# Performance work log

Measured on AMD Instinct MI355X. Metric: run time of the kernel, lower is better.

Reference implementation:

```python
"""Two layers of a chunk-causal hybrid streaming-encoder trunk.

Each layer (all sub-layers pre-RMSNorm + adaLN shift/scale/gate from c):
  x += 0.5 * gate1 * SwiGLU_1(mod(norm(x)))                 (macaron half-step FFN)
  x += gate2 * W_out( sum_n sigmoid(g_n(h)) * P_n(branch_n(h)) ),  h = mod(norm(x))
       branch A: chunked attention, own chunk + 8 previous chunks, per-head
                 learned bias indexed by clipped relative distance, QK-norm
       branch B: multi-scale trailing-window average pooling minus token,
                 per-group linear map, per-channel scale
       branch C: forgetting attention (FoX): per-head forget gates, cumulative
                 log-forget bias on logits, frame-causal, QK-norm
  x += 0.5 * gate3 * SwiGLU_2(mod(norm(x)))                 (macaron half-step FFN)

Inputs: x (BATCH, SEQ, D_MODEL) f32, c (BATCH, D_MODEL) f32, per-layer stacked weights.
Output: (BATCH, SEQ, D_MODEL).
"""
import jax, jax.numpy as jnp
from jax import lax
import numpy as np

D_MODEL = 1024
BATCH = 2
SEQ = 8192
DEPTH = 2

CHUNK = 64
LEFT_CHUNKS = 8
BAND = (LEFT_CHUNKS + 1) * CHUNK
HEAD_DIM = 64
N_HEADS_A = 8
N_HEADS_C = 8
WIDTH_A = N_HEADS_A * HEAD_DIM
WIDTH_C = N_HEADS_C * HEAD_DIM
POOL_WINDOWS = (2, 4, 8, 16)
N_POOL_GROUPS = 4
POOL_GROUP_DIM = 128
WIDTH_B = N_POOL_GROUPS * POOL_GROUP_DIM
REL_CLIP = 128
N_REL = 2 * REL_CLIP + 1
N_BRANCHES = 3
D_FF = 2816
Q_BLOCK = 128
N_MOD = 9
EPS = 1e-6
NEG_INF = -1e30

SPLIT_SIZES = (WIDTH_A, WIDTH_A, WIDTH_A, WIDTH_B, WIDTH_C, WIDTH_C, WIDTH_C, N_HEADS_C, N_BRANCHES * D_MODEL)
D_IN = sum(SPLIT_SIZES)
SPLIT_POINTS = tuple(int(p) for p in np.cumsum(SPLIT_SIZES)[:-1])


def rms_norm(x, gain):
    xf = x.astype(jnp.float32)
    y = xf * lax.rsqrt(jnp.mean(xf * xf, axis=-1, keepdims=True) + EPS)
    return (y * gain.astype(jnp.float32)).astype(x.dtype)


def modulate(h, shift, scale):
    return h * (1 + scale[:, None, :]) + shift[:, None, :]


def swiglu(h, w_gate, w_up, w_down):
    return (jax.nn.silu(h @ w_gate) * (h @ w_up)) @ w_down


def chunked_relpos_attention(q, k, v, gq, gk, rel_bias):
    B, S, H, dh = q.shape
    nc = S // CHUNK
    qf = rms_norm(q, gq).astype(jnp.float32) * (dh ** -0.5)
    kf = rms_norm(k, gk).astype(jnp.float32)
    qc = qf.reshape(B, nc, CHUNK, H, dh)
    pad = ((0, 0), (LEFT_CHUNKS * CHUNK, 0), (0, 0), (0, 0))
    kp = jnp.pad(kf, pad).reshape(B, nc + LEFT_CHUNKS, CHUNK, H, dh)
    vp = jnp.pad(v, pad).reshape(B, nc + LEFT_CHUNKS, CHUNK, H, dh)
    band_idx = np.arange(nc)[:, None] + np.arange(LEFT_CHUNKS + 1)[None, :]
    kb = kp[:, band_idx].reshape(B, nc, BAND, H, dh)
    vb = vp[:, band_idx].reshape(B, nc, BAND, H, dh)
    logits = jnp.einsum('bnqhd,bnkhd->bhnqk', qc, kb)
    rel = np.arange(CHUNK)[:, None] + LEFT_CHUNKS * CHUNK - np.arange(BAND)[None, :]
    rel_idx = np.clip(rel, -REL_CLIP, REL_CLIP) + REL_CLIP
    bias = rel_bias[:, rel_idx].astype(jnp.float32)
    valid = np.repeat(band_idx >= LEFT_CHUNKS, CHUNK, axis=1)
    logits = jnp.where(valid[None, None, :, None, :], logits + bias[None, :, None], NEG_INF)
    p = jax.nn.softmax(logits, axis=-1).astype(v.dtype)
    out = jnp.einsum('bhnqk,bnkhd->bnqhd', p, vb)
    return out.reshape(B, S, H * dh)


def multiscale_pool(u, w_pool, pool_scale):
    B, S, _ = u.shape
    uf = u.astype(jnp.float32)
    cs = jnp.concatenate([jnp.zeros((B, 1, WIDTH_B), jnp.float32), jnp.cumsum(uf, axis=1)], axis=1)
    t = jnp.arange(S, dtype=jnp.float32)
    diffs = []
    for g, w in enumerate(POOL_WINDOWS):
        sl = slice(g * POOL_GROUP_DIM, (g + 1) * POOL_GROUP_DIM)
        csg = cs[:, :, sl]
        upper = csg[:, 1:]
        lower = jnp.pad(csg[:, :S + 1 - w], ((0, 0), (w - 1, 0), (0, 0)))
        count = jnp.minimum(t + 1, float(w))[None, :, None]
        diffs.append((upper - lower) / count - uf[:, :, sl])
    d = jnp.stack(diffs, axis=2).astype(u.dtype)
    y = jnp.einsum('bsgc,gce->bsge', d, w_pool).reshape(B, S, WIDTH_B)
    return y * pool_scale


def forgetting_attention(q, k, v, gq, gk, f_logit):
    B, S, H, dh = q.shape
    qf = rms_norm(q, gq).astype(jnp.float32) * (dh ** -0.5)
    kf = rms_norm(k, gk).astype(jnp.float32)
    cum_logf = jnp.cumsum(jax.nn.log_sigmoid(f_logit.astype(jnp.float32)), axis=1)
    cum_k = cum_logf.transpose(0, 2, 1)
    kpos = jnp.arange(S)

    def block(i):
        start = i * Q_BLOCK
        qb = lax.dynamic_slice_in_dim(qf, start, Q_BLOCK, axis=1)
        cq = lax.dynamic_slice_in_dim(cum_k, start, Q_BLOCK, axis=2)
        logits = jnp.einsum('bqhd,bkhd->bhqk', qb, kf) + (cq[..., None] - cum_k[:, :, None, :])
        qpos = start + jnp.arange(Q_BLOCK)
        mask = kpos[None, :] <= qpos[:, None]
        logits = jnp.where(mask[None, None], logits, NEG_INF)
        p = jax.nn.softmax(logits, axis=-1).astype(v.dtype)
        return jnp.einsum('bhqk,bkhd->bqhd', p, v)

    out = lax.map(block, jnp.arange(S // Q_BLOCK))
    return out.transpose(1, 0, 2, 3, 4).reshape(B, S, H * dh)


def hybrid_mixer(h, w_in, qk_gain, rel_bias, forget_bias, w_pool, pool_scale, w_branch, w_out):
    B, S, _ = h.shape
    proj = h @ w_in
    qa, ka, va, ub, qc, kc, vc, f_lin, g_lin = jnp.split(proj, SPLIT_POINTS, axis=-1)
    ha = lambda t: t.reshape(B, S, N_HEADS_A, HEAD_DIM)
    hc = lambda t: t.reshape(B, S, N_HEADS_C, HEAD_DIM)
    ya = chunked_relpos_attention(ha(qa), ha(ka), ha(va), qk_gain[0], qk_gain[1], rel_bias)
    yb = multiscale_pool(ub, w_pool, pool_scale)
    yc = forgetting_attention(hc(qc), hc(kc), hc(vc), qk_gain[2], qk_gain[3], f_lin + forget_bias)
    ys = jnp.stack([ya, yb, yc], axis=2)
    branch = jnp.einsum('bsnw,nwd->bsnd', ys, w_branch)
    gates = jax.nn.sigmoid(g_lin.reshape(B, S, N_BRANCHES, D_MODEL))
    merged = jnp.sum(gates * branch, axis=2)
    return merged @ w_out


def setup_inputs(seed: int = 0) -> dict:
    key = jax.random.key(seed)
    ks = jax.random.split(key, 18)
    nrm = lambda k, shape, s: jax.random.normal(k, shape, jnp.float32) * s
    return {
        "x": nrm(ks[0], (BATCH, SEQ, D_MODEL), 1.0),
        "c": nrm(ks[1], (BATCH, D_MODEL), 1.0),
        "w_ada": nrm(ks[2], (DEPTH, D_MODEL, N_MOD * D_MODEL), 0.5 * D_MODEL ** -0.5),
        "b_ada": nrm(ks[3], (DEPTH, N_MOD * D_MODEL), 0.02),
        "norm_gain": 1.0 + nrm(ks[4], (DEPTH, 3, D_MODEL), 0.05),
        "ffn_w_gate": nrm(ks[5], (DEPTH, 2, D_MODEL, D_FF), D_MODEL ** -0.5),
        "ffn_w_up": nrm(ks[6], (DEPTH, 2, D_MODEL, D_FF), D_MODEL ** -0.5),
        "ffn_w_down": nrm(ks[7], (DEPTH, 2, D_FF, D_MODEL), D_FF ** -0.5),
        "w_in": nrm(ks[8], (DEPTH, D_MODEL, D_IN), D_MODEL ** -0.5),
        "qk_gain": 1.0 + nrm(ks[9], (DEPTH, 4, HEAD_DIM), 0.05),
        "rel_bias": nrm(ks[10], (DEPTH, N_HEADS_A, N_REL), 0.5),
        "forget_bias": 1.0 + 3.0 * jax.random.uniform(ks[11], (DEPTH, N_HEADS_C), jnp.float32),
        "w_pool": nrm(ks[12], (DEPTH, N_POOL_GROUPS, POOL_GROUP_DIM, POOL_GROUP_DIM), POOL_GROUP_DIM ** -0.5),
        "pool_scale": 1.0 + nrm(ks[13], (DEPTH, WIDTH_B), 0.05),
        "w_branch": nrm(ks[14], (DEPTH, N_BRANCHES, WIDTH_A, D_MODEL), WIDTH_A ** -0.5),
        "w_out": nrm(ks[15], (DEPTH, D_MODEL, D_MODEL), D_MODEL ** -0.5),
    }


def reference(x, c, w_ada, b_ada, norm_gain, ffn_w_gate, ffn_w_up, ffn_w_down, w_in, qk_gain,
              rel_bias, forget_bias, w_pool, pool_scale, w_branch, w_out):
    B = x.shape[0]
    c_act = jax.nn.silu(c)
    for l in range(DEPTH):
        mod = (c_act @ w_ada[l] + b_ada[l]).reshape(B, N_MOD, D_MODEL)
        h = modulate(rms_norm(x, norm_gain[l, 0]), mod[:, 0], mod[:, 1])
        x = x + 0.5 * mod[:, 2][:, None, :] * swiglu(h, ffn_w_gate[l, 0], ffn_w_up[l, 0], ffn_w_down[l, 0])
        h = modulate(rms_norm(x, norm_gain[l, 1]), mod[:, 3], mod[:, 4])
        x = x + mod[:, 5][:, None, :] * hybrid_mixer(h, w_in[l], qk_gain[l], rel_bias[l], forget_bias[l],
                                                      w_pool[l], pool_scale[l], w_branch[l], w_out[l])
        h = modulate(rms_norm(x, norm_gain[l, 2]), mod[:, 6], mod[:, 7])
        x = x + 0.5 * mod[:, 8][:, None, :] * swiglu(h, ffn_w_gate[l, 1], ffn_w_up[l, 1], ffn_w_down[l, 1])
    return x
```

## Files before the change

### kernel.hip

```cpp
#include <hip/hip_runtime.h>
#include <hip/hip_cooperative_groups.h>
#include <hip/hip_bf16.h>
#include <cstdio>
#include <cstdint>
#include <cmath>
namespace cg = cooperative_groups;

namespace pg8 {
#define PG8_LAS __attribute__((address_space(3)))
typedef unsigned short bf16_t;
typedef short bf16x8 __attribute__((ext_vector_type(8)));
typedef float f32x4 __attribute__((ext_vector_type(4)));
typedef unsigned u32x4 __attribute__((ext_vector_type(4)));
constexpr int BM = 256, BK = 64, HALF = 128, HTB = HALF * BK * 2  , STAGE_BYTES = 8 * HTB, NXCD = 8, WGM = 8;

__host__ __device__ __forceinline__ int lds_byte(int r, int c) { const int st = (r >> 4) * 2 + (c >> 5), rr = r & 15, cc = c & 31, ob = rr * 64 + cc * 2; return st * 1024 + (ob ^ (((ob >> 9) & 1) << 5)); }
__host__ __device__ __forceinline__ void stage_rc(int b, int& R, int& C) { const int st = b / 1024, sb = b % 1024, swz = sb ^ (((sb >> 9) & 1) << 5); R = (st >> 1) * 16 + swz / 64; C = (st & 1) * 32 + (swz % 64) / 2; }
__host__ __device__ __forceinline__ int perm32(int rho) { const int n = rho >> 4, i = rho & 15; return 8 * (i >> 2) + 4 * n + (i & 3); }

struct Unit { int pm, pn, roff, nai; };
struct Gemm { const bf16_t* A; const bf16_t* Bt; int M, N, K; int a_tiles; size_t a_stride; };

struct StaticOrder {
    static constexpr bool KEEP = false;
// ... 336 lines not shown
typedef float f32x4a __attribute__((ext_vector_type(4)));
template<int MODE> __device__ __forceinline__ void hook(f32x16&p0,f32x16&p1,int t,int NT,int qrel,int hi,lds_fptr tab,int dbase,int ibase){
  if(MODE==0){
    const lds_fptr tb=tab+64*t+4*hi;
    #pragma unroll
    for(int g=0;g<4;++g){ const f32x4a a=*(const __attribute__((address_space(3))) f32x4a*)(tb+8*g); const f32x4a c=*(const __attribute__((address_space(3))) f32x4a*)(tb+32+8*g);
      p0[4*g+0]+=a.x;p0[4*g+1]+=a.y;p0[4*g+2]+=a.z;p0[4*g+3]+=a.w; p1[4*g+0]+=c.x;p1[4*g+1]+=c.y;p1[4*g+2]+=c.z;p1[4*g+3]+=c.w; }
    const int jb=t-(NT-4); if(jb>=0)cmask(p0,p1,jb,qrel,hi);
  } else {
    const int delta=dbase-t;
    if(delta<0||delta>8){
      #pragma unroll
      for(int r=0;r<16;++r){p0[r]=NEGBIG;p1[r]=NEGBIG;}
    } else if(delta>=3){ const float cf=tab[256];
      #pragma unroll
      for(int r=0;r<16;++r){p0[r]+=cf;p1[r]+=cf;}
    } else { const int ib=64*delta+ibase-4*hi;
      #pragma unroll
      for(int r=0;r<16;++r){ const int kc=(r&3)+8*(r>>2); int i0=ib-kc, i1=ib-32-kc; i0=i0>256?256:i0; i1=i1>256?256:i1; p0[r]+=tab[i0]; p1[r]+=tab[i1]; }
    }
  }
}
__device__ __forceinline__ void glds16(const void*gsrc,unsigned lds_dst){unsigned keep;
  asm volatile("s_mov_b32 %0, m0\n\ts_mov_b32 m0, %2\n\ts_nop 0\n\tglobal_load_lds_dwordx4 %1, off\n\ts_mov_b32 m0, %0":"=&s"(keep):"v"(gsrc),"s"(lds_dst):"memory");}
__device__ __forceinline__ float max3f(float a,float b,float c){float r;asm("v_max3_f32 %0, %1, %2, %3":"=v"(r):"v"(a),"v"(b),"v"(c));return r;}
__device__ __forceinline__ float max2f(float a,float b){float r;asm("v_max_f32_e32 %0, %1, %2":"=v"(r):"v"(a),"v"(b));return r;}
__device__ __forceinline__ float fadd_s(float a,float b){float r;asm("v_add_f32_e32 %0, %1, %2":"=v"(r):"v"(a),"v"(b));return r;}
__device__ __forceinline__ float fsub_s(float a,float b){float r;asm("v_sub_f32_e32 %0, %1, %2":"=v"(r):"v"(a),"v"(b));return r;}
typedef float f32x2_t __attribute__((ext_vector_type(2))); typedef __bf16 bf16x2_t __attribute__((ext_vector_type(2)));
__device__ __forceinline__ unsigned cvtpk_s(float lo,float hi){f32x2_t v={lo,hi};bf16x2_t b=__builtin_convertvector(v,bf16x2_t);return __builtin_bit_cast(unsigned,b);}
#define WAIT_BAR(N) asm volatile("s_waitcnt vmcnt(" #N ") lgkmcnt(0)\n\ts_barrier":::"memory")

__device__ __forceinline__ void qkt(f32x16&p0,f32x16&p1,const char*Kslot,const bf16x8*qr,const f32x16&negm,int r32,int hi){
  const char*kb=Kslot+hi*1024+r32*16;
  #pragma unroll
  for(int d0=0;d0<4;++d0){
    const bf16x8 b0=*reinterpret_cast<const bf16x8*>(kb+d0*2048);
    const bf16x8 b1=*reinterpret_cast<const bf16x8*>(kb+d0*2048+512);
    if(d0==0){p0=__builtin_amdgcn_mfma_f32_32x32x16_bf16(b0,qr[0],negm,0,0,0);p1=__builtin_amdgcn_mfma_f32_32x32x16_bf16(b1,qr[0],negm,0,0,0);}
    else{p0=__builtin_amdgcn_mfma_f32_32x32x16_bf16(b0,qr[d0],p0,0,0,0);p1=__builtin_amdgcn_mfma_f32_32x32x16_bf16(b1,qr[d0],p1,0,0,0);}}
}
typedef __attribute__((address_space(3))) const char* lds_cptr;
typedef short v4i16_t __attribute__((ext_vector_type(4)));
__device__ __forceinline__ void kload8(bf16x8*kf,lds_cptr kp){
  kf[0]=*(const __attribute__((address_space(3))) bf16x8*)(kp);      kf[1]=*(const __attribute__((address_space(3))) bf16x8*)(kp+512);
  kf[2]=*(const __attribute__((address_space(3))) bf16x8*)(kp+2048); kf[3]=*(const __attribute__((address_space(3))) bf16x8*)(kp+2560);
  kf[4]=*(const __attribute__((address_space(3))) bf16x8*)(kp+4096); kf[5]=*(const __attribute__((address_space(3))) bf16x8*)(kp+4608);
  kf[6]=*(const __attribute__((address_space(3))) bf16x8*)(kp+6144); kf[7]=*(const __attribute__((address_space(3))) bf16x8*)(kp+6656);
}
__device__ __forceinline__ void kload2(bf16x8*kf,lds_cptr kp,int j){ kf[2*j]=*(const __attribute__((address_space(3))) bf16x8*)(kp+j*2048); kf[2*j+1]=*(const __attribute__((address_space(3))) bf16x8*)(kp+j*2048+512); }
__device__ __forceinline__ s16x4 vtr(lds_cptr p){ return __builtin_bit_cast(s16x4,__builtin_amdgcn_ds_read_tr16_b64_v4i16((__attribute__((address_space(3))) v4i16_t*)p)); }
__device__ __forceinline__ float rowmax(const f32x16&p0,const f32x16&p1){
  float a=max3f(p0[0],p0[1],p1[0]),b=max3f(p0[2],p0[3],p1[1]);a=max3f(a,p1[2],p1[3]);
  #pragma unroll
  for(int r=4;r<16;r+=4){a=max3f(a,p0[r],p0[r+1]);b=max3f(b,p0[r+2],p0[r+3]);a=max3f(a,p1[r],p1[r+1]);b=max3f(b,p1[r+2],p1[r+3]);}
  const float m=max2f(a,b);
  auto rr=__builtin_amdgcn_permlane32_swap(__float_as_uint(m),__float_as_uint(m),false,false);
  return max2f(__uint_as_float(rr[0]),__uint_as_float(rr[1]));
}
__device__ __forceinline__ void pv(f32x16*o,int vb,bf16x8 pa0,bf16x8 pa1,bf16x8 pa2,bf16x8 pa3){
  #pragma unroll
  for(int d0=0;d0<2;++d0){s16x4 lo[4],hi[4];
    #pragma unroll
    for(int ks=0;ks<4;++ks){
      asm volatile("ds_read_b64_tr_b16 %0,%1 offset:%c2":"=&v"(lo[ks]):"v"(vb),"i"(d0*4096+ks*1024):"memory");
      asm volatile("ds_read_b64_tr_b16 %0,%1 offset:%c2":"=&v"(hi[ks]):"v"(vb),"i"(d0*4096+ks*1024+512):"memory");}
    asm volatile("s_waitcnt lgkmcnt(0)":::"memory");SBAR();
    #define PK(k) (bf16x8){lo[k][0],lo[k][1],lo[k][2],lo[k][3],hi[k][0],hi[k][1],hi[k][2],hi[k][3]}
    o[d0]=__builtin_amdgcn_mfma_f32_32x32x16_bf16(pa0,PK(0),o[d0],0,0,0);
    o[d0]=__builtin_amdgcn_mfma_f32_32x32x16_bf16(pa1,PK(1),o[d0],0,0,0);
    o[d0]=__builtin_amdgcn_mfma_f32_32x32x16_bf16(pa2,PK(2),o[d0],0,0,0);
    o[d0]=__builtin_amdgcn_mfma_f32_32x32x16_bf16(pa3,PK(3),o[d0],0,0,0);
    #undef PK
  }
}

#ifndef ATTN_STORE16
#define ATTN_STORE16(p,v) (*(u32x4*)(p)=(v))
#endif
template<int MODE,int THRL> __device__ __forceinline__ void attn_unit(int b,int h,int qb,const bf16*Q,const bf16*__restrict__ K,const bf16*__restrict__ V,bf16*O,char*shm,const float*aux0,const float*aux1,const float*aux2){
  int tid_l=threadIdx.x; asm volatile("":"+v"(tid_l)); const int tid=tid_l,lane=tid&63,r32=lane&31,hi=lane>>5; const int wid=__builtin_amdgcn_readfirstlane(tid>>6);
  const long rowbase=(long)b*SEQ; const int q0=qb*QB;
  const bf16*Qw=Q+(rowbase+q0+wid*QBLK)*DM+h*D;
  bf16x8 qr[4];
  #pragma unroll
  for(int d0=0;d0<4;++d0)qr[d0]=*reinterpret_cast<const bf16x8*>(&Qw[(long)r32*DM+d0*16+hi*8]);
  float cvk[16];
  int T0;
  if(MODE==1){ T0=(4*qb-8)>0?(4*qb-8):0; }
  else {
    const lds_fptr bp0=(lds_fptr)((lds_cptr)shm+TAB_OFF)+8192;
    const float*cum0=aux0+(long)(b*NHEAD+h)*SEQ; const int ntp=q0/KVBLK, nkeys0=q0+QB;
    #pragma unroll
    for(int u=0;u<16;++u){ const int jj=tid+512*u; cvk[u]=(jj<nkeys0)?cum0[jj]:0.f; }
    float gq=fabsf(aux2[128+lane]), gk=fabsf(aux2[192+lane]); const float cq0=cum0[q0];
    const float ce0=(lane<ntp)?cum0[64*lane+63]:0.f, ce1=(lane+64<ntp)?cum0[64*(lane+64)+63]:0.f;
    if(wid==0){ const float a=aux1[(b*128+lane)*32+h], c=aux1[(b*128+64+lane)*32+h]; float sa=a, sc=c;
      #pragma unroll
      for(int o=1;o<64;o<<=1){ const float ta=__shfl_up(sa,o), tc=__shfl_up(sc,o); if(lane>=o){sa+=ta;sc+=tc;} }
      const float tot=__shfl(sa,63); bp0[lane]=sa-a; bp0[64+lane]=tot+sc-c; }
    asm volatile("s_waitcnt vmcnt(0) lgkmcnt(0)\n\ts_barrier":::"memory");
    #pragma unroll
    for(int o=1;o<64;o<<=1){ gq=fmaxf(gq,__shfl_xor(gq,o)); gk=fmaxf(gk,__shfl_xor(gk,o)); }
    const float thr=-(cq0+bp0[q0>>6])*LOG2E-(2.05f*8.f*LOG2E*gq*gk+44.f);
    bool c0=false,c1=false;
    if(lane<ntp) c0=(-(ce0+bp0[lane])*LOG2E<thr);
    if(lane+64<ntp) c1=(-(ce1+bp0[lane+64])*LOG2E<thr);
    const int cnt=__popcll(__ballot(c0))+__popcll(__ballot(c1));
    T0=__builtin_amdgcn_readfirstlane(cnt&~1);
  }
  const bf16*Kh=K+(rowbase+(long)T0*KVBLK)*DM+h*D,*Vh=V+(rowbase+(long)T0*KVBLK)*DM+h*D;
  const unsigned lds0=(unsigned)(uintptr_t)shm;
  float*wsf=(float*)(shm+LDS_WS)+wid*64;
  const bf16*ksrc=Kh+(long)lane*DM+wid*8;
  const bf16*vsrc=Vh+(long)(16*(wid&3)+(lane>>2))*DM+(wid>>2)*32+(lane&3)*8;
  const unsigned kdst=lds0+LDS_K+wid*1024, vdst=lds0+LDS_V+wid*1024;
  #define DMA_K(t,slot) glds16(ksrc+(long)(t)*KVBLK*DM,(unsigned)__builtin_amdgcn_readfirstlane(kdst+(slot)))
  #define DMA_V(t,slot) glds16(vsrc+(long)(t)*KVBLK*DM,(unsigned)__builtin_amdgcn_readfirstlane(vdst+(slot)))
  const int vb0=(int)(lds0+LDS_V)+((lane>>4)&1)*32+(lane&3)*8+(4*hi+((lane&15)>>2))*64;
  const char*Kbase=shm+LDS_K; bf16x8 kf[8];
  const lds_cptr shm3=(lds_cptr)shm; const lds_cptr kp0=shm3+LDS_K+hi*1024+r32*16; const lds_cptr vp0=shm3+LDS_V+((lane>>4)&1)*32+(lane&3)*8+(4*hi+((lane&15)>>2))*64;
  const int NT=(q0+QB)/KVBLK-T0;
  const lds_fptr tab=(lds_fptr)(shm3+TAB_OFF);
  const int dbase=4*qb+(wid>>1)-T0, ibase=32*(wid&1)+r32+128; const lds_fptr tabh=(MODE==0)?tab+64*T0:tab;
  if(MODE==0){
    const lds_fptr bp=tab+8192;
    const int nkeys=q0+QB;
    #pragma unroll
    for(int u=0;u<16;++u){ const int jj=tid+512*u; if(jj>=64*T0&&jj<nkeys) tab[jj]=-(cvk[u]+bp[jj>>6])*LOG2E; }
  } else {
    if(tid<257) tab[tid]=aux0[tid]*LOG2E;
  }
  DMA_K(0,0);DMA_V(0,0);DMA_K(1,SLOTB);
  float mhat=0.f,l_reg=0.f;f32x16 o[2];o[0]=f32x16{};o[1]=f32x16{};f32x16 negm=f32x16{};asm volatile("":"+v"(negm));
  const int qrel=wid*QBLK+r32;
  #define CMASK(P0,P1,t) hook<MODE>(P0,P1,(t),NT,qrel,hi,tabh,dbase,ibase)
  bool resc=false;
  #define START(P0,P1) do{ const float rm=rowmax(P0,P1); resc=false; \
    { const float dl=rm; mhat=fadd_s(mhat,dl); \
      _Pragma("unroll") for(int r=0;r<16;++r){P0[r]=fsub_s(P0[r],dl);P1[r]=fsub_s(P1[r],dl);} \
      _Pragma("unroll") for(int r=0;r<16;++r)negm[r]=-mhat; asm volatile("":"+v"(negm)); } \
    _Pragma("unroll") for(int r=0;r<16;++r)P0[r]=__builtin_amdgcn_exp2f(P0[r]); }while(0)
  #define RESC() do{ if(resc){ asm volatile("s_waitcnt lgkmcnt(0)":::"memory"); \
      _Pragma("unroll") for(int d_=0;d_<2;++d_) _Pragma("unroll") for(int r=0;r<16;++r)o[d_][r]*=wsf[crow(r,hi)]; } }while(0)
  f32x16 pA0,pA1,pB0,pB1;
  int sl_prev=0,sl_cur=0,sl_next=SLOTB;
  #define ROT() do{sl_prev=sl_cur;sl_cur=sl_next;sl_next=(sl_next==(NSLOT-1)*SLOTB)?0:sl_next+SLOTB;}while(0)
  DMA_K(2,2*SLOTB);
  WAIT_BAR(3);
  qkt(pA0,pA1,Kbase,qr,negm,r32,hi);asm volatile("s_nop 15\n\ts_nop 7":"+v"(pA0),"+v"(pA1));CMASK(pA0,pA1,0);
  START(pA0,pA1);
  _Pragma("unroll") for(int r=0;r<16;++r)pA1[r]=__builtin_amdgcn_exp2f(pA1[r]);
  WAIT_BAR(0);
  DMA_K(3,0);DMA_V(1,SLOTB);
  ROT();
  kload8(kf,kp0+sl_cur);
  WAIT_BAR(2);
  s16x4 vlo[8],vhi[8]; u32x4 pw0,pw1,pw2,pw3;
  #define PKW(P,B) cvtpk_s(P[B],P[B+1])
  #define PAF(k) __builtin_bit_cast(bf16x8,pw##k)
  #define VFR(i) (bf16x8){vlo[i][0],vlo[i][1],vlo[i][2],vlo[i][3],vhi[i][0],vhi[i][1],vhi[i][2],vhi[i][3]}
  #define PIN(x) asm volatile("":"+v"(x))
  #define MX3(a,b,c) __builtin_fmaxf(__builtin_fmaxf((a),(b)),(c))
  #define GAPA(MF,A0,A1,A2,A3,W0,W1,PW) do{ MF; sacc+=A0; sacc+=A1; sacc+=A2; sacc+=A3; PIN(sacc); W0; W1; PIN(PW); SBAR(); }while(0)
  #define EX(v) __builtin_amdgcn_exp2f(v)
  #define GAPB(MF,X,B) do{ MF; X[B]=EX(X[B]); X[B+1]=EX(X[B+1]); X[B+2]=EX(X[B+2]); X[B+3]=EX(X[B+3]); PIN(X); SBAR(); }while(0)
  #define VRD(i) do{ vlo[i]=vtr(vp_+(((i)>>2)*4096+((i)&3)*1024)); vhi[i]=vtr(vp_+(((i)>>2)*4096+((i)&3)*1024+512)); }while(0)
  #define KRD(G,j) do{ if(G){ kload2(kf,kp0+sl_next,j); SBAR(); } }while(0)
  #define STEP(C0,C1,P0,P1,t,GK,GV,GL) do{ SBAR(); \
    const lds_cptr vp_=vp0+sl_prev; \
    VRD(0); SBAR(); float sacc=(P0[0]+P0[1]); \
    GAPA(C0=__builtin_amdgcn_mfma_f32_32x32x16_bf16(kf[0],qr[0],negm,0,0,0), P0[2],P0[3],P0[4],P0[5],     pw0[0]=PKW(P0,0), pw0[1]=PKW(P0,2), pw0); \
    VRD(4); SBAR(); GAPA(C1=__builtin_amdgcn_mfma_f32_32x32x16_bf16(kf[1],qr[0],negm,0,0,0), P0[6],P0[7],P0[8],P0[9],     pw0[2]=PKW(P0,4), pw0[3]=PKW(P0,6), pw0); \
    VRD(1); SBAR(); GAPA(C0=__builtin_amdgcn_mfma_f32_32x32x16_bf16(kf[2],qr[1],C0,0,0,0),   P0[10],P0[11],P0[12],P0[13], pw1[0]=PKW(P0,8), pw1[1]=PKW(P0,10), pw1); \
    VRD(5); SBAR(); GAPA(C1=__builtin_amdgcn_mfma_f32_32x32x16_bf16(kf[3],qr[1],C1,0,0,0),   P0[14],P0[15],P1[0],P1[1],   pw1[2]=PKW(P0,12),pw1[3]=PKW(P0,14), pw1); \
    VRD(2); SBAR(); GAPA(C0=__builtin_amdgcn_mfma_f32_32x32x16_bf16(kf[4],qr[2],C0,0,0,0),   P1[2],P1[3],P1[4],P1[5],     pw2[0]=PKW(P1,0), pw2[1]=PKW(P1,2), pw2); \
    VRD(6); SBAR(); GAPA(C1=__builtin_amdgcn_mfma_f32_32x32x16_bf16(kf[5],qr[2],C1,0,0,0),   P1[6],P1[7],P1[8],P1[9],     pw2[2]=PKW(P1,4), pw2[3]=PKW(P1,6), pw2); \
    VRD(3); SBAR(); GAPA(C0=__builtin_amdgcn_mfma_f32_32x32x16_bf16(kf[6],qr[3],C0,0,0,0),   P1[10],P1[11],P1[12],P1[13], pw3[0]=PKW(P1,8), pw3[1]=PKW(P1,10), pw3); \
    VRD(7); SBAR(); GAPA(C1=__builtin_amdgcn_mfma_f32_32x32x16_bf16(kf[7],qr[3],C1,0,0,0),   P1[14],P1[15],0.f,0.f,       pw3[2]=PKW(P1,12),pw3[3]=PKW(P1,14), pw3); \
    l_reg+=sacc; \
    if(GK){DMA_K((t)+3,sl_cur);} if(GV){DMA_V((t)+1,sl_next);} \
    CMASK(C0,C1,t); \
    { float a=MX3(C0[0],C0[1],C1[0]),b=MX3(C0[2],C0[3],C1[1]); a=MX3(a,C1[2],C1[3]); \
      _Pragma("unroll") for(int r=4;r<16;r+=4){a=MX3(a,C0[r],C0[r+1]);b=MX3(b,C0[r+2],C0[r+3]);a=MX3(a,C1[r],C1[r+1]);b=MX3(b,C1[r+2],C1[r+3]);} \
      float rm=__builtin_fmaxf(a,b); { auto rr=__builtin_amdgcn_permlane32_swap(__float_as_uint(rm),__float_as_uint(rm),false,false); rm=__builtin_fmaxf(__uint_as_float(rr[0]),__uint_as_float(rr[1])); } \
      resc=false; \
      if(__builtin_expect(__any(rm>(float)THRL),0)){ const float dl=__builtin_fmaxf(rm,0.f); mhat+=dl; \
        _Pragma("unroll") for(int r=0;r<16;++r){C0[r]-=dl;C1[r]-=dl;} \
        _Pragma("unroll") for(int r=0;r<16;++r)negm[r]=-mhat; asm volatile("":"+v"(negm)); \
        const float f=__builtin_amdgcn_exp2f(-dl); l_reg*=f; if(hi==0)wsf[r32]=f; resc=true; } } \
    SBAR(); \
    GAPB(o[0]=__builtin_amdgcn_mfma_f32_32x32x16_bf16(PAF(0),VFR(0),o[0],0,0,0), C0,0); \
    GAPB(o[1]=__builtin_amdgcn_mfma_f32_32x32x16_bf16(PAF(0),VFR(4),o[1],0,0,0), C0,4); \
    KRD(GL,0); GAPB(o[0]=__builtin_amdgcn_mfma_f32_32x32x16_bf16(PAF(1),VFR(1),o[0],0,0,0), C0,8); \
    KRD(GL,1); GAPB(o[1]=__builtin_amdgcn_mfma_f32_32x32x16_bf16(PAF(1),VFR(5),o[1],0,0,0), C0,12); \
    KRD(GL,2); GAPB(o[0]=__builtin_amdgcn_mfma_f32_32x32x16_bf16(PAF(2),VFR(2),o[0],0,0,0), C1,0); \
    KRD(GL,3); GAPB(o[1]=__builtin_amdgcn_mfma_f32_32x32x16_bf16(PAF(2),VFR(6),o[1],0,0,0), C1,4); \
    GAPB(o[0]=__builtin_amdgcn_mfma_f32_32x32x16_bf16(PAF(3),VFR(3),o[0],0,0,0), C1,8); \
    GAPB(o[1]=__builtin_amdgcn_mfma_f32_32x32x16_bf16(PAF(3),VFR(7),o[1],0,0,0), C1,12); \
    }while(0)
  int t=1;
  for(;t+5<NT;t+=2){
    STEP(pB0,pB1,pA0,pA1,t,true,true,true);     WAIT_BAR(2); RESC(); ROT();
    STEP(pA0,pA1,pB0,pB1,t+1,true,true,true);   WAIT_BAR(2); RESC(); ROT();
  }
  #define ENDW(tt) do{ if((tt)+3<NT){WAIT_BAR(2);} else if((tt)+2<NT){WAIT_BAR(1);} else {WAIT_BAR(0);} }while(0)
  for(;t+1<NT;t+=2){
    STEP(pB0,pB1,pA0,pA1,t,(t+3<NT),(t+1<NT),(t+1<NT));       ENDW(t);   RESC(); ROT();
    STEP(pA0,pA1,pB0,pB1,t+1,(t+4<NT),(t+2<NT),(t+2<NT));     ENDW(t+1); RESC(); ROT();
  }
  STEP(pB0,pB1,pA0,pA1,NT-1,false,false,false); RESC();
  { float sacc=pB0[0]+pB0[1]; _Pragma("unroll") for(int r=2;r<16;++r)sacc+=pB0[r]; _Pragma("unroll") for(int r=0;r<16;++r)sacc+=pB1[r]; l_reg+=sacc;
    pw0=(u32x4){PKW(pB0,0),PKW(pB0,2),PKW(pB0,4),PKW(pB0,6)};pw1=(u32x4){PKW(pB0,8),PKW(pB0,10),PKW(pB0,12),PKW(pB0,14)};pw2=(u32x4){PKW(pB1,0),PKW(pB1,2),PKW(pB1,4),PKW(pB1,6)};pw3=(u32x4){PKW(pB1,8),PKW(pB1,10),PKW(pB1,12),PKW(pB1,14)};
    SBAR(); pv(o,vb0+sl_cur,PAF(0),PAF(1),PAF(2),PAF(3)); }
  #undef PKW
  #undef PAF
// ... 207 lines not shown
            transpose_item(ARG_IN(7) + (size_t)(l * 2 + j) * 2816 * 1024, 1024, 64 * kb, 32 * nb, WD + (size_t)j * 1024 * 2816, 2816, 32 * nb, scr, lane);
        } else if ((r -= IT_DN) < IT_IN) { const int kb = r / 208, nb = r % 208, L0 = 32 * nb, c0 = L0 < 3584 ? L0 : L0 + 8, pn = L0 >> 8, w = L0 & 255, hh = w >> 6, dh = (w >> 5) & 1;
            transpose_item(ARG_IN(8) + (size_t)l * 1024 * DIN, DIN, 64 * kb, c0, WIN, 1024, 256 * pn + 128 * dh + 32 * hh, scr, lane);
        } else if ((r -= IT_IN) < IT_BR) { const int n = (r / 256) * 2; r %= 256; const int kb = r / 32, nb = r % 32;
            transpose_item(ARG_IN(14) + (size_t)(l * 3 + n) * 512 * 1024, 1024, 64 * kb, 32 * nb, WBR, 512, n * 1024 + 32 * nb, scr, lane);
        } else if ((r -= IT_BR) < IT_WO) { const int kb = r / 32, nb = r % 32; transpose_item(ARG_IN(15) + (size_t)l * 1024 * 1024, 1024, 64 * kb, 32 * nb, WO, 1024, 32 * nb, scr, lane);
        } else { r -= IT_WO; float* WF = (float*)(ws_ + WS_WF); const int i = r * 64 + lane, hh = i >> 10, k = i & 1023; WF[i] = (ARG_IN(8) + (size_t)l * 1024 * DIN)[(size_t)k * DIN + 3584 + hh]; }
    }
}

__device__ __forceinline__ float log_sigmoid_f(float x) { return fminf(x, 0.f) - log1pf(__expf(-fabsf(x))); }

template <bool MIX>
__device__ __forceinline__ void norm_phase(const float* xin, int l, int sub, LAS unsigned char* lds, int vcu, int G, int tid, int wave, int lane) {
    unsigned char* ws_ = ARG_WS; const float* gain = ARG_IN(4) + (size_t)(l * 3 + sub) * 1024; const float* MOD = (const float*)(ws_ + WS_MOD);
    const float* shift = MOD + (size_t)(l * 2) * 9216 + (3 * sub) * 1024; const float* scale = shift + 1024;
    bf16* XN = (bf16*)(ws_ + WS_XN);
    LAS float* wfs = (LAS float*)lds; LAS float* lfs = (LAS float*)(lds + 32768);
    if (MIX) { const float* WF = (const float*)(ws_ + WS_WF); for (int i = tid; i < 8192; i += 512) wfs[i] = WF[i]; __syncthreads(); }
    for (int blk = vcu; blk < 256; blk += G) {
        const int b = blk >> 7;
#pragma unroll (MIX ? 2 : 4)
        for (int i = 0; i < 8; ++i) { const int rl = wave * 8 + i, row = blk * 64 + rl;
            const f32x4* xr = (const f32x4*)(xin + (size_t)row * 1024) + lane;
            f32x4 v[4]; float ss = 0.f;
#pragma unroll
            for (int j = 0; j < 4; ++j) { v[j] = xr[64 * j]; ss += (v[j].x * v[j].x + v[j].y * v[j].y) + (v[j].z * v[j].z + v[j].w * v[j].w); }
            const float rstd = 1.0f / sqrtf(wave_sum(ss) * (1.0f / 1024.0f) + 1e-6f);
            unsigned long long* o8 = (unsigned long long*)(XN + (size_t)row * 1024) + lane;
#pragma unroll
            for (int j = 0; j < 4; ++j) { const f32x4 g = ((const f32x4*)gain)[64 * j + lane], sc = ((const f32x4*)(scale + b * 9216))[64 * j + lane], sh = ((const f32x4*)(shift + b * 9216))[64 * j + lane];
                v[j] = (v[j] * rstd * g) * (1.0f + sc) + sh;
                o8[64 * j] = (unsigned long long)pk2(v[j].x, v[j].y) | ((unsigned long long)pk2(v[j].z, v[j].w) << 32); }
            if (MIX) { float keep = 0.f;
#pragma unroll
                for (int hh = 0; hh < 8; ++hh) { float p = 0.f;
#pragma unroll
                    for (int j = 0; j < 4; ++j) { const f32x4 w = *(const LAS f32x4*)(wfs + hh * 1024 + 4 * (64 * j + lane)); p += (v[j].x * w.x + v[j].y * w.y) + (v[j].z * w.z + v[j].w * w.w); }
                    p = wave_sum(p); keep = (lane == hh) ? p : keep; }
                if (lane < 8) lfs[rl * 8 + lane] = log_sigmoid_f(keep + ARG_IN(11)[l * 8 + lane]); }
        }
        if (MIX) { __syncthreads();
            float* CUM = (float*)(ws_ + WS_CUM); float* BT = (float*)(ws_ + WS_BT);
            float s = lfs[lane * 8 + wave];
#pragma unroll
            for (int o = 1; o < 64; o <<= 1) { const float t = __shfl_up(s, o); if (lane >= o) s += t; }
            CUM[(size_t)(b * 8 + wave) * SEQ + (blk & 127) * 64 + lane] = s; if (lane == 63) BT[blk * 32 + wave] = s;
            __syncthreads(); }
    }
}

__device__ __forceinline__ void f_phase(int l, LAS unsigned char* lds, int vcu, int G, int tid, int wave, int lane) {
    unsigned char* ws_ = ARG_WS; const bf16* XN = (const bf16*)(ws_ + WS_XN); const float* fb = ARG_IN(11) + l * 8;
    LAS float* wfs = (LAS float*)lds; LAS float* lfs = (LAS float*)(lds + 32768);
    { const float* WF = (const float*)(ws_ + WS_WF); for (int i = tid; i < 8192; i += 512) wfs[i] = WF[i]; __syncthreads(); }
    for (int blk = vcu; blk < 256; blk += G) {
        const int b = blk >> 7;
#pragma unroll 2
        for (int i = 0; i < 8; ++i) { const int rl = wave * 8 + i, row = blk * 64 + rl;
            const v4u* xr = (const v4u*)(XN + (size_t)row * 1024) + lane;
            const v4u a = xr[0], c = xr[64];
            const f32x4 h0 = {__uint_as_float(a.x << 16), __uint_as_float(a.x & 0xffff0000u), __uint_as_float(a.y << 16), __uint_as_float(a.y & 0xffff0000u)};
            const f32x4 h1 = {__uint_as_float(a.z << 16), __uint_as_float(a.z & 0xffff0000u), __uint_as_float(a.w << 16), __uint_as_float(a.w & 0xffff0000u)};
            const f32x4 h2 = {__uint_as_float(c.x << 16), __uint_as_float(c.x & 0xffff0000u), __uint_as_float(c.y << 16), __uint_as_float(c.y & 0xffff0000u)};
            const f32x4 h3 = {__uint_as_float(c.z << 16), __uint_as_float(c.z & 0xffff0000u), __uint_as_float(c.w << 16), __uint_as_float(c.w & 0xffff0000u)};
            float keep = 0.f;
#pragma unroll
            for (int hh = 0; hh < 8; ++hh) { const LAS f32x4* w = (const LAS f32x4*)(wfs + hh * 1024 + 8 * lane);
                const f32x4 w0 = w[0], w1 = w[1], w2 = w[128], w3 = w[129];
                float p = ((h0.x * w0.x + h0.y * w0.y) + (h0.z * w0.z + h0.w * w0.w)) + ((h1.x * w1.x + h1.y * w1.y) + (h1.z * w1.z + h1.w * w1.w))
                        + ((h2.x * w2.x + h2.y * w2.y) + (h2.z * w2.z + h2.w * w2.w)) + ((h3.x * w3.x + h3.y * w3.y) + (h3.z * w3.z + h3.w * w3.w));
                p = wave_sum(p); keep = (lane == hh) ? p : keep; }
            if (lane < 8) lfs[rl * 8 + lane] = log_sigmoid_f(keep + fb[lane]); }
        __syncthreads();
        { float* CUM = (float*)(ws_ + WS_CUM); float* BT = (float*)(ws_ + WS_BT);
          float s = lfs[lane * 8 + wave];
#pragma unroll
          for (int o = 1; o < 64; o <<= 1) { const float t = __shfl_up(s, o); if (lane >= o) s += t; }
          CUM[(size_t)(b * 8 + wave) * SEQ + (blk & 127) * 64 + lane] = s; if (lane == 63) BT[blk * 32 + wave] = s; }
        __syncthreads();
    }
}

__device__ __forceinline__ void pool_phase(const bf16* UB, bf16* DD, int vcu, int G, int tid) {
    for (int blk = vcu; blk < 256; blk += G) {
        const int t0 = (blk & 127) * 64, ch = (tid & 63) * 8, w = 2 << (ch >> 7);
        for (int i = 0; i < 8; ++i) { const int rl = (tid >> 6) + 8 * i, t = t0 + rl; const size_t row = (size_t)blk * 64 + rl; const int cnt = (t + 1 < w) ? t + 1 : w;
            float s[8], cur[8];
#pragma unroll
            for (int e = 0; e < 8; ++e) { s[e] = 0.f; cur[e] = 0.f; }
#pragma unroll
            for (int q = 0; q < 16; ++q) if (q < cnt) { const v4u u = *(const v4u*)(UB + (row - q) * 512 + ch);
                const float f[8] = {__uint_as_float(u.x << 16), __uint_as_float(u.x & 0xffff0000u), __uint_as_float(u.y << 16), __uint_as_float(u.y & 0xffff0000u), __uint_as_float(u.z << 16), __uint_as_float(u.z & 0xffff0000u), __uint_as_float(u.w << 16), __uint_as_float(u.w & 0xffff0000u)};
#pragma unroll
                for (int e = 0; e < 8; ++e) { s[e] += f[e]; if (q == 0) cur[e] = f[e]; } }
            const float inv = 1.0f / (float)cnt; v4u o;
            o.x = pk2(s[0] * inv - cur[0], s[1] * inv - cur[1]); o.y = pk2(s[2] * inv - cur[2], s[3] * inv - cur[3]); o.z = pk2(s[4] * inv - cur[4], s[5] * inv - cur[5]); o.w = pk2(s[6] * inv - cur[6], s[7] * inv - cur[7]);
            *(v4u*)(DD + row * 512 + ch) = o; }
    }
}

__global__ void __launch_bounds__(NWAVES * 64, 2) mk_fwd(Args) {
    extern __shared__ __attribute__((aligned(16))) unsigned char lds_raw[];
    cg::grid_group grid = cg::this_grid();
    LAS unsigned char* lds = (LAS unsigned char*)lds_raw;
    const int tid = threadIdx.x, lane = tid & 63, wave = __builtin_amdgcn_readfirstlane(tid >> 6);
    const int G = gridDim.x, bx = blockIdx.x, vcu = (G % 8 == 0) ? (bx % 8) * (G / 8) + bx / 8 : bx;
    constexpr size_t SLOT_E = (size_t)M * 512;
    constexpr int NOSPLIT = 1 << 30;
    typedef pg8::bf16_t pbf;
#define CG_SYNC() do { asm volatile("s_waitcnt vmcnt(0) lgkmcnt(0)" ::: "memory"); __syncthreads(); grid.sync(); __builtin_amdgcn_fence(__ATOMIC_ACQUIRE, "agent"); asm volatile("s_waitcnt vmcnt(0)" ::: "memory"); __syncthreads(); } while (0)
#define GRID_SYNC() do { asm volatile("s_waitcnt lgkmcnt(0)" ::: "memory"); XcdBarrier b_; b_.bar = (unsigned*)(ARG_WS + WS_CTL); b_.x = xb_xcc_id(); b_.st = (volatile LAS unsigned*)(lds + 131072 + 256); xcd_barrier(b_); } while (0)
#define FRESH() int G_ = G, bx_ = bx, vcu_ = vcu, tid_ = tid; asm volatile("" : "+s"(G_), "+s"(bx_), "+s"(vcu_), "+v"(tid_)); const int lane_ = tid_ & 63; (void)lane_; (void)bx_
    volatile LAS unsigned* bst = (volatile LAS unsigned*)(lds + 131072 + 256);
    if (tid < 2) bst[tid] = 0u;
    __syncthreads();
    (void)xcd_barrier_post((unsigned*)(ARG_WS + WS_CTL), bst);
    if (arg_cg_seam()) CG_SYNC();
    { FRESH(); mod_phase(0, 32, lds, vcu_, G_, tid_, wave, lane_); }
    GRID_SYNC();
    { FRESH(); norm_phase<false>(ARG_IN(0), 0, 0, lds, vcu_, G_, tid_, wave, lane_); }
    { FRESH(); mod_phase(32, 288, lds, vcu_, G_, tid_, wave, lane_); }
    { FRESH(); weights_phase(0, lds, vcu_, G_, wave, lane_); }
    GRID_SYNC();
    for (int l = 0; l < 2; ++l) {
        if (l == 1) { FRESH(); weights_phase(1, lds, vcu_, G_, wave, lane_); GRID_SYNC(); }
        for (int f = 0; f < 2; ++f) {
#ifndef NO_N
#endif
            {
                FRESH(); unsigned char* ws = ARG_WS;
                pg8::Gemm g{(const pbf*)(ws + WS_XN), (const pbf*)(ws + WS_WGU) + (size_t)f * NGU * 1024, M, NGU, D, NOSPLIT, 0}; pg8::StaticOrder S; S.init(M, NGU, G_, bx_); S.tail = 1;
                pg8::EpiSwiglu E{(pbf*)(ws + WS_BIG), FF};
#ifndef NO_GU
                pg8::gemm_phase<pg8::EpiSwiglu, pg8::StaticOrder, true, true>(lds, g, S, E);
#endif
            }
            GRID_SYNC();
            {
                FRESH(); unsigned char* ws = ARG_WS; float* outp = ARG_OUT;
                pg8::Gemm g{(const pbf*)(ws + WS_BIG), (const pbf*)(ws + WS_WD) + (size_t)f * 1024 * FF, M, D, FF, NOSPLIT, 0}; pg8::StaticOrder S; S.init(M, D, G_, bx_);
                const int nl = (f == 0) ? l : 1, nsub = (f == 0) ? 1 : 0, bank = (f == 0) ? 3 + l : 2, donorm = (f == 0 || l == 0) ? 1 : 0;
                const float* ng_ = ARG_IN(4) + (size_t)(nl * 3 + nsub) * 1024; const float* xin_ = ARG_IN(0);
                const float* nm_ = (const float*)(ws + WS_MOD) + (size_t)(nl * 2) * 9216 + (size_t)(3 * nsub) * 1024;
                pg8::EpiResid E{(f == 0 && l == 0) ? xin_ : (const float*)outp, outp, (const float*)(ws + WS_MOD) + (size_t)(l * 2) * 9216 + (f == 0 ? 2 : 8) * 1024,
                                (pbf*)(ws + WS_XN), ng_, nm_, nm_ + 1024, (float*)(ws + WS_XBUF), (unsigned*)(ws + WS_CTL) + 4096 + bank * 4096, 0.5f, donorm};
#ifndef NO_RES
                pg8::gemm_phase<pg8::EpiResid, pg8::StaticOrder, false, true>(lds, g, S, E);
#endif
            }
            GRID_SYNC();
            if (f == 0) {
                {
                    FRESH(); f_phase(l, lds, vcu_, G_, tid_, wave, lane_); unsigned char* ws = ARG_WS;
                    pg8::Gemm g{(const pbf*)(ws + WS_XN), (const pbf*)(ws + WS_WIN), M, NIN, D, NOSPLIT, 0}; pg8::StaticOrder S; S.init(M, NIN, G_, bx_); S.tail = 1;
                    LAS float* gl = (LAS float*)(lds + 131072 + 1024); if (tid_ < 256) gl[tid_] = (ARG_IN(9) + l * 256)[tid_]; __syncthreads();
                    pg8::EpiInproj E{(pbf*)(ws + WS_BIG), (pbf*)(ws + WS_G), (const LAS float*)gl};
#ifndef NO_IN
                    pg8::gemm_phase<pg8::EpiInproj, pg8::StaticOrder, true, true>(lds, g, S, E);
#endif
                }
                GRID_SYNC();
                {
                    FRESH(); unsigned char* ws = ARG_WS; pbf* SL = (pbf*)(ws + WS_BIG);
#ifndef NO_POOL
                    pool_phase((const bf16*)(SL + 5 * SLOT_E), (bf16*)(SL + 1 * SLOT_E), vcu_, G_, tid_);
#endif
                    using abf = attn_body::bf16;
                    volatile LAS int* hmap = (volatile LAS int*)(lds + 131072 + 288);
                    if (tid_ < 8) { const float* fbp = ARG_IN(11) + l * 8; const float fh = fbp[tid_]; int rank = 0;
#pragma unroll
                        for (int jj = 0; jj < 8; ++jj) { const float fj = fbp[jj]; rank += (fj > fh || (fj == fh && jj < tid_)) ? 1 : 0; }
                        hmap[rank] = tid_; }
                    __syncthreads();
                    for (int uu = vcu_; uu < 256; uu += G_) { const int bh = uu >> 4, s = uu & 15, b = bh >> 3, r = bh & 7;
#ifndef NO_ATTN0
                        for (int i = 0; i < 2; ++i) { const int h = __builtin_amdgcn_readfirstlane(hmap[i ? 7 - r : r]);
                            attn_body::attn_unit<0, 24>(b, h, i ? s : 31 - s, (const abf*)(SL + 2 * SLOT_E), (const abf*)(SL + 6 * SLOT_E), (const abf*)(SL + 7 * SLOT_E), (abf*)(SL + 2 * SLOT_E), (char*)lds_raw, (const float*)(ws + WS_CUM), (const float*)(ws + WS_BT), ARG_IN(9) + l * 256); }
#endif
#ifndef NO_ATTN1
                        for (int i = 0; i < 2; ++i)
// ... 51 lines not shown
```

Baseline: 2.276 ms.

## Use sliding-window sums in pooling and defer loads in attention prologue

After: 2.233 ms. No clear change (-1.9%).

```diff
diff --git a/kernel.hip b/kernel.hip
--- a/kernel.hip
+++ b/kernel.hip
@@ -442,30 +442,23 @@
   int tid_l=threadIdx.x; asm volatile("":"+v"(tid_l)); const int tid=tid_l,lane=tid&63,r32=lane&31,hi=lane>>5; const int wid=__builtin_amdgcn_readfirstlane(tid>>6);
   const long rowbase=(long)b*SEQ; const int q0=qb*QB;
   const bf16*Qw=Q+(rowbase+q0+wid*QBLK)*DM+h*D;
-  bf16x8 qr[4];
-  #pragma unroll
-  for(int d0=0;d0<4;++d0)qr[d0]=*reinterpret_cast<const bf16x8*>(&Qw[(long)r32*DM+d0*16+hi*8]);
-  float cvk[16];
   int T0;
   if(MODE==1){ T0=(4*qb-8)>0?(4*qb-8):0; }
   else {
     const lds_fptr bp0=(lds_fptr)((lds_cptr)shm+TAB_OFF)+8192;
-    const float*cum0=aux0+(long)(b*NHEAD+h)*SEQ; const int ntp=q0/KVBLK, nkeys0=q0+QB;
-    #pragma unroll
-    for(int u=0;u<16;++u){ const int jj=tid+512*u; cvk[u]=(jj<nkeys0)?cum0[jj]:0.f; }
-    float gq=fabsf(aux2[128+lane]), gk=fabsf(aux2[192+lane]); const float cq0=cum0[q0];
-    const float ce0=(lane<ntp)?cum0[64*lane+63]:0.f, ce1=(lane+64<ntp)?cum0[64*(lane+64)+63]:0.f;
     if(wid==0){ const float a=aux1[(b*128+lane)*32+h], c=aux1[(b*128+64+lane)*32+h]; float sa=a, sc=c;
       #pragma unroll
       for(int o=1;o<64;o<<=1){ const float ta=__shfl_up(sa,o), tc=__shfl_up(sc,o); if(lane>=o){sa+=ta;sc+=tc;} }
       const float tot=__shfl(sa,63); bp0[lane]=sa-a; bp0[64+lane]=tot+sc-c; }
     asm volatile("s_waitcnt vmcnt(0) lgkmcnt(0)\n\ts_barrier":::"memory");
+    const float*cum0=aux0+(long)(b*NHEAD+h)*SEQ; const int ntp=q0/KVBLK;
+    float gq=fabsf(aux2[128+lane]), gk=fabsf(aux2[192+lane]);
     #pragma unroll
     for(int o=1;o<64;o<<=1){ gq=fmaxf(gq,__shfl_xor(gq,o)); gk=fmaxf(gk,__shfl_xor(gk,o)); }
-    const float thr=-(cq0+bp0[q0>>6])*LOG2E-(2.05f*8.f*LOG2E*gq*gk+44.f);
+    const float thr=-(cum0[q0]+bp0[q0>>6])*LOG2E-(2.05f*8.f*LOG2E*gq*gk+44.f);
     bool c0=false,c1=false;
-    if(lane<ntp) c0=(-(ce0+bp0[lane])*LOG2E<thr);
-    if(lane+64<ntp) c1=(-(ce1+bp0[lane+64])*LOG2E<thr);
+    if(lane<ntp) c0=(-(cum0[64*lane+63]+bp0[lane])*LOG2E<thr);
+    if(lane+64<ntp) c1=(-(cum0[64*(lane+64)+63]+bp0[lane+64])*LOG2E<thr);
     const int cnt=__popcll(__ballot(c0))+__popcll(__ballot(c1));
     T0=__builtin_amdgcn_readfirstlane(cnt&~1);
   }
@@ -485,13 +478,19 @@
   const int dbase=4*qb+(wid>>1)-T0, ibase=32*(wid&1)+r32+128; const lds_fptr tabh=(MODE==0)?tab+64*T0:tab;
   if(MODE==0){
     const lds_fptr bp=tab+8192;
-    const int nkeys=q0+QB;
-    #pragma unroll
-    for(int u=0;u<16;++u){ const int jj=tid+512*u; if(jj>=64*T0&&jj<nkeys) tab[jj]=-(cvk[u]+bp[jj>>6])*LOG2E; }
+    const int nkeys=q0+QB; const float*cum=aux0+(long)(b*NHEAD+h)*SEQ;
+    for(int j0=64*T0+tid;j0<nkeys;j0+=2048){ float cv[4];
+      #pragma unroll
+      for(int u4=0;u4<4;++u4){const int jj=j0+512*u4; cv[u4]=(jj<nkeys)?cum[jj]:0.f;}
+      #pragma unroll
+      for(int u4=0;u4<4;++u4){const int jj=j0+512*u4; if(jj<nkeys) tab[jj]=-(cv[u4]+bp[jj>>6])*LOG2E;} }
   } else {
     if(tid<257) tab[tid]=aux0[tid]*LOG2E;
   }
   DMA_K(0,0);DMA_V(0,0);DMA_K(1,SLOTB);
+  bf16x8 qr[4];
+  #pragma unroll
+  for(int d0=0;d0<4;++d0)qr[d0]=*reinterpret_cast<const bf16x8*>(&Qw[(long)r32*DM+d0*16+hi*8]);
   float mhat=0.f,l_reg=0.f;f32x16 o[2];o[0]=f32x16{};o[1]=f32x16{};f32x16 negm=f32x16{};asm volatile("":"+v"(negm));
   const int qrel=wid*QBLK+r32;
   #define CMASK(P0,P1,t) hook<MODE>(P0,P1,(t),NT,qrel,hi,tabh,dbase,ibase)
@@ -865,21 +864,33 @@
     }
 }
 
+__device__ __forceinline__ void pool_un8(const v4u u, float (&f)[8]) {
+    f[0] = __uint_as_float(u.x << 16); f[1] = __uint_as_float(u.x & 0xffff0000u); f[2] = __uint_as_float(u.y << 16); f[3] = __uint_as_float(u.y & 0xffff0000u);
+    f[4] = __uint_as_float(u.z << 16); f[5] = __uint_as_float(u.z & 0xffff0000u); f[6] = __uint_as_float(u.w << 16); f[7] = __uint_as_float(u.w & 0xffff0000u);
+}
 __device__ __forceinline__ void pool_phase(const bf16* UB, bf16* DD, int vcu, int G, int tid) {
     for (int blk = vcu; blk < 256; blk += G) {
-        const int t0 = (blk & 127) * 64, ch = (tid & 63) * 8, w = 2 << (ch >> 7);
-        for (int i = 0; i < 8; ++i) { const int rl = (tid >> 6) + 8 * i, t = t0 + rl; const size_t row = (size_t)blk * 64 + rl; const int cnt = (t + 1 < w) ? t + 1 : w;
-            float s[8], cur[8];
-#pragma unroll
-            for (int e = 0; e < 8; ++e) { s[e] = 0.f; cur[e] = 0.f; }
-#pragma unroll
-            for (int q = 0; q < 16; ++q) if (q < cnt) { const v4u u = *(const v4u*)(UB + (row - q) * 512 + ch);
-                const float f[8] = {__uint_as_float(u.x << 16), __uint_as_float(u.x & 0xffff0000u), __uint_as_float(u.y << 16), __uint_as_float(u.y & 0xffff0000u), __uint_as_float(u.z << 16), __uint_as_float(u.z & 0xffff0000u), __uint_as_float(u.w << 16), __uint_as_float(u.w & 0xffff0000u)};
-#pragma unroll
-                for (int e = 0; e < 8; ++e) { s[e] += f[e]; if (q == 0) cur[e] = f[e]; } }
-            const float inv = 1.0f / (float)cnt; v4u o;
+        const int ch = (tid & 63) * 8, lg = ch >> 7, w = 2 << lg, wv = tid >> 6, tr0 = (blk & 127) * 64 + wv * 8; const size_t row0 = (size_t)blk * 64 + wv * 8;
+        v4u u[23];
+#pragma unroll
+        for (int k = 0; k < 23; ++k) { const int d = k - 15; const bool need = (d >= 1 - w) && (tr0 + d >= 0);
+            u[k] = (v4u){0u, 0u, 0u, 0u}; if (need) u[k] = *(const v4u*)(UB + (row0 + d) * 512 + ch); }
+        float s[8];
+#pragma unroll
+        for (int e = 0; e < 8; ++e) s[e] = 0.f;
+#pragma unroll
+        for (int k = 0; k < 16; ++k) { float f[8]; pool_un8(u[k], f);
+#pragma unroll
+            for (int e = 0; e < 8; ++e) s[e] += f[e]; }
+#pragma unroll
+        for (int i = 0; i < 8; ++i) { float cur[8]; pool_un8(u[15 + i], cur);
+            if (i > 0) {
+                const v4u uo = (lg == 0) ? u[13 + i] : (lg == 1) ? u[11 + i] : (lg == 2) ? u[7 + i] : u[i - 1]; float old[8]; pool_un8(uo, old);
+#pragma unroll
+                for (int e = 0; e < 8; ++e) s[e] += cur[e] - old[e]; }
+            const int t = tr0 + i, cnt = (t + 1 < w) ? t + 1 : w; const float inv = 1.0f / (float)cnt; v4u o;
             o.x = pk2(s[0] * inv - cur[0], s[1] * inv - cur[1]); o.y = pk2(s[2] * inv - cur[2], s[3] * inv - cur[3]); o.z = pk2(s[4] * inv - cur[4], s[5] * inv - cur[5]); o.w = pk2(s[6] * inv - cur[6], s[7] * inv - cur[7]);
-            *(v4u*)(DD + row * 512 + ch) = o; }
+            *(v4u*)(DD + (row0 + i) * 512 + ch) = o; }
     }
 }
 
```
